# Optimization experiments

Hardware: AMD Instinct MI355X
Metric: run time of the kernel (lower is better)

Reference implementation:

```python
import math
import jax, jax.numpy as jnp
from jax import lax
import numpy as np

D_MODEL = 2048
BATCH = 16
SEQ = 2048
DEPTH = 1
DEC_BATCH = 8
DEC_SEQ = 64
PAST_LEN = 1024

CHUNK = 64
Q_BLOCK = 128
N_MEM = 256
EPS = 1e-6
SSD_D_INNER = D_MODEL
SSD_HEAD_DIM = 64
SSD_HEADS = SSD_D_INNER // SSD_HEAD_DIM
SSD_GROUPS = 4
SSD_D_STATE = 128
SSD_CONV = 4
SSD_CONV_CH = SSD_D_INNER + 2 * SSD_GROUPS * SSD_D_STATE
FOX_HEADS = 16
FOX_HEAD_DIM = 128
FOX_WIDTH = FOX_HEADS * FOX_HEAD_DIM
FORGET_BIAS_INIT = 3.0
MEM_HEADS = 4
MEM_HEAD_DIM = 512
MEM_WIDTH = MEM_HEADS * MEM_HEAD_DIM
SIZES = [SSD_D_INNER, SSD_CONV_CH, SSD_HEADS, FOX_WIDTH, FOX_WIDTH, FOX_WIDTH, FOX_WIDTH, FOX_HEADS,
         MEM_WIDTH, MEM_WIDTH, D_MODEL, D_MODEL, D_MODEL]
IN_WIDTH = sum(SIZES)
SPLITS = [int(v) for v in np.cumsum(SIZES)[:-1]]


def rmsnorm(x, g):
    xf = x.astype(jnp.float32)
    y = xf * lax.rsqrt(jnp.mean(xf * xf, axis=-1, keepdims=True) + EPS)
    return (y * g.astype(jnp.float32)).astype(x.dtype)


def causal_conv(x_pad, w, b):
    T = x_pad.shape[1] - (SSD_CONV - 1)
    out = b
    for i in range(SSD_CONV):
        out = out + x_pad[:, i:i + T] * w[i]
    return out


def ssd_scan(x, dt, A, Bm, Cm, h0, chunk):
    f32 = jnp.float32
    b, T, H, P = x.shape
    G, N = Bm.shape[2], Bm.shape[3]
    J = H // G
    nc = T // chunk
    xc = x.astype(f32).reshape(b, nc, chunk, G, J, P)
    Bc = Bm.astype(f32).reshape(b, nc, chunk, G, N)
    Cc = Cm.astype(f32).reshape(b, nc, chunk, G, N)
    dtc = dt.reshape(b, nc, chunk, G, J)
    acum = jnp.cumsum(dtc * A.reshape(G, J), axis=2)
    tri = (jnp.arange(chunk)[:, None] >= jnp.arange(chunk)[None, :])[:, :, None, None]
    diff = acum[:, :, :, None] - acum[:, :, None]
    ldec = jnp.exp(jnp.where(tri, diff, -jnp.inf))
    cb = jnp.einsum('bclgn,bcsgn->bclsg', Cc, Bc)
    m = cb[..., None] * ldec * dtc[:, :, None]
    y_diag = jnp.einsum('bclsgj,bcsgjp->bclgjp', m, xc)
    w_end = jnp.exp(acum[:, :, -1:] - acum) * dtc
    states = jnp.einsum('bcsgn,bcsgjp->bcgjpn', Bc, xc * w_end[..., None])
    chunk_dec = jnp.exp(acum[:, :, -1])

    def step(h, inp):
        dec, st = inp
        return h * dec[..., None, None] + st, h

    h_init = h0.astype(f32).reshape(b, G, J, P, N)
    h_final, h_in = lax.scan(step, h_init, (jnp.moveaxis(chunk_dec, 1, 0), jnp.moveaxis(states, 1, 0)))
    h_in = jnp.moveaxis(h_in, 0, 1)
    y_off = jnp.einsum('bclgn,bcgjpn->bclgjp', Cc, h_in) * jnp.exp(acum)[..., None]
    y = (y_diag + y_off).reshape(b, T, H, P)
    return y, h_final.reshape(b, H, P, N)


def fox_attend(q, k, v, cq, ck, q_pos, k_pos):
    s = jnp.einsum('bqhd,bkhd->bhqk', q, k).astype(jnp.float32) * (FOX_HEAD_DIM ** -0.5)
    s = s + jnp.transpose(cq, (0, 2, 1))[..., None] - jnp.transpose(ck, (0, 2, 1))[:, :, None, :]
    mask = k_pos[None, :] <= q_pos[:, None]
    p = jax.nn.softmax(jnp.where(mask, s, -jnp.inf), axis=-1).astype(v.dtype)
    return jnp.einsum('bhqk,bkhd->bqhd', p, v)


def mem_kv(mem, g_mem, w_mem_kv):
    b = mem.shape[0]
    kv = rmsnorm(mem, g_mem) @ w_mem_kv
    k, v = jnp.split(kv, [MEM_WIDTH], axis=-1)
    return (k.reshape(b, N_MEM, MEM_HEADS, MEM_HEAD_DIM), v.reshape(b, N_MEM, MEM_HEADS, MEM_HEAD_DIM))


def mem_attend(q, k, v):
    s = jnp.einsum('bqhd,bkhd->bhqk', q, k).astype(jnp.float32) * (MEM_HEAD_DIM ** -0.5)
    p = jax.nn.softmax(s, axis=-1).astype(v.dtype)
    return jnp.einsum('bhqk,bkhd->bqhd', p, v)


def mixer_layer(x, conv_buf, h0, k_past, v_past, logf_past, mem_k, mem_v,
                g_norm, w_in, w_conv, b_conv, dt_bias, a_log, d_skip, g_ssd_out, b_forget,
                w_o_ssd, w_o_fox, w_o_mem, w_out, ssd_chunk, q_block):
    f32 = jnp.float32
    b, T, _ = x.shape
    P = k_past.shape[1]
    h = rmsnorm(x, g_norm)
    u = h @ w_in
    z, xbc, dt_raw, fq, fk, fv, fg, ff, mq, mg, gs, gf, gm = jnp.split(u, SPLITS, axis=-1)

    xbc_pad = jnp.concatenate([conv_buf.astype(xbc.dtype), xbc], axis=1)
    new_conv = xbc_pad[:, -(SSD_CONV - 1):]
    xbc_c = jax.nn.silu(causal_conv(xbc_pad, w_conv, b_conv))
    xs, Bm, Cm = jnp.split(xbc_c, [SSD_D_INNER, SSD_D_INNER + SSD_GROUPS * SSD_D_STATE], axis=-1)
    dt = jax.nn.softplus(dt_raw.astype(f32) + dt_bias.astype(f32))
    A = -jnp.exp(a_log.astype(f32))
    xh = xs.reshape(b, T, SSD_HEADS, SSD_HEAD_DIM)
    y, h_final = ssd_scan(xh, dt, A, Bm.reshape(b, T, SSD_GROUPS, SSD_D_STATE),
                          Cm.reshape(b, T, SSD_GROUPS, SSD_D_STATE), h0, ssd_chunk)
    y = (y + d_skip.astype(f32)[:, None] * xh.astype(f32)).reshape(b, T, SSD_D_INNER).astype(x.dtype)
    y_ssd = rmsnorm(y * jax.nn.silu(z), g_ssd_out)

    q = fq.reshape(b, T, FOX_HEADS, FOX_HEAD_DIM)
    k_new = fk.reshape(b, T, FOX_HEADS, FOX_HEAD_DIM)
    v_new = fv.reshape(b, T, FOX_HEADS, FOX_HEAD_DIM)
    logf_new = jax.nn.log_sigmoid(ff.astype(f32) + b_forget.astype(f32))
    k_all = jnp.concatenate([k_past.astype(k_new.dtype), k_new], axis=1)
    v_all = jnp.concatenate([v_past.astype(v_new.dtype), v_new], axis=1)
    c_all = jnp.cumsum(jnp.concatenate([logf_past.astype(f32), logf_new], axis=1), axis=1)
    k_pos = jnp.arange(P + T)
    q_pos = P + jnp.arange(T)
    cq = c_all[:, P:]
    if q_block is None:
        o = fox_attend(q, k_all, v_all, cq, c_all, q_pos, k_pos)
    else:
        nb = T // q_block
        qb = q.reshape(b, nb, q_block, FOX_HEADS, FOX_HEAD_DIM).transpose(1, 0, 2, 3, 4)
        cqb = cq.reshape(b, nb, q_block, FOX_HEADS).transpose(1, 0, 2, 3)
        pb = q_pos.reshape(nb, q_block)
        o = lax.map(lambda a: fox_attend(a[0], k_all, v_all, a[1], c_all, a[2], k_pos), (qb, cqb, pb))
        o = o.transpose(1, 0, 2, 3, 4)
    y_fox = o.reshape(b, T, FOX_WIDTH) * jax.nn.silu(fg)

    om = mem_attend(mq.reshape(b, T, MEM_HEADS, MEM_HEAD_DIM), mem_k.astype(mq.dtype), mem_v.astype(mq.dtype))
    y_mem = om.reshape(b, T, MEM_WIDTH) * jax.nn.silu(mg)

    merged = (jax.nn.sigmoid(gs) * (y_ssd @ w_o_ssd) + jax.nn.sigmoid(gf) * (y_fox @ w_o_fox)
              + jax.nn.sigmoid(gm) * (y_mem @ w_o_mem))
    x_out = x + merged @ w_out
    return x_out, new_conv, h_final, k_new, v_new, logf_new


def setup_inputs(seed: int = 0) -> dict:
    key = jax.random.key(seed)
    ks = jax.random.split(key, 32)
    f32 = jnp.float32

    def nrm(k, shape, scale):
        return jax.random.normal(k, shape, f32) * scale

    L = DEPTH
    dt0 = jnp.exp(jax.random.uniform(ks[14], (L, SSD_HEADS), f32, math.log(1e-3), math.log(1e-1)))
    return {
        'x_prompt': nrm(ks[0], (BATCH, SEQ, D_MODEL), 1.0),
        'x_sample': nrm(ks[1], (DEC_BATCH, DEC_SEQ, D_MODEL), 1.0),
        'mem_prompt': nrm(ks[2], (BATCH, N_MEM, D_MODEL), 1.0),
        'cache_fox_k': nrm(ks[3], (L, DEC_BATCH, PAST_LEN, FOX_HEADS, FOX_HEAD_DIM), 1.0),
        'cache_fox_v': nrm(ks[4], (L, DEC_BATCH, PAST_LEN, FOX_HEADS, FOX_HEAD_DIM), 1.0),
        'cache_fox_logf': jax.nn.log_sigmoid(FORGET_BIAS_INIT + nrm(ks[5], (L, DEC_BATCH, PAST_LEN, FOX_HEADS), 1.0)),
        'state_ssd': nrm(ks[6], (L, DEC_BATCH, SSD_HEADS, SSD_HEAD_DIM, SSD_D_STATE), 0.1),
        'state_ssd_conv': nrm(ks[7], (L, DEC_BATCH, SSD_CONV - 1, SSD_CONV_CH), 1.0),
        'cache_mem_k': nrm(ks[8], (L, DEC_BATCH, N_MEM, MEM_HEADS, MEM_HEAD_DIM), 1.0),
        'cache_mem_v': nrm(ks[9], (L, DEC_BATCH, N_MEM, MEM_HEADS, MEM_HEAD_DIM), 1.0),
        'g_norm': 1.0 + nrm(ks[10], (L, D_MODEL), 0.01),
        'w_in': nrm(ks[11], (L, D_MODEL, IN_WIDTH), D_MODEL ** -0.5),
        'w_conv': nrm(ks[12], (L, SSD_CONV, SSD_CONV_CH), SSD_CONV ** -0.5),
        'b_conv': nrm(ks[13], (L, SSD_CONV_CH), 0.01),
        'dt_bias': dt0 + jnp.log(-jnp.expm1(-dt0)),
        'a_log': jnp.log(jax.random.uniform(ks[15], (L, SSD_HEADS), f32, 1.0, 16.0)),
        'd_skip': 1.0 + nrm(ks[16], (L, SSD_HEADS), 0.01),
        'g_ssd_out': 1.0 + nrm(ks[17], (L, SSD_D_INNER), 0.01),
        'b_forget': FORGET_BIAS_INIT + nrm(ks[18], (L, FOX_HEADS), 0.5),
        'g_mem': 1.0 + nrm(ks[19], (L, D_MODEL), 0.01),
        'w_mem_kv': nrm(ks[20], (L, D_MODEL, 2 * MEM_WIDTH), D_MODEL ** -0.5),
        'w_o_ssd': nrm(ks[21], (L, SSD_D_INNER, D_MODEL), SSD_D_INNER ** -0.5),
        'w_o_fox': nrm(ks[22], (L, FOX_WIDTH, D_MODEL), FOX_WIDTH ** -0.5),
        'w_o_mem': nrm(ks[23], (L, MEM_WIDTH, D_MODEL), MEM_WIDTH ** -0.5),
        'w_out': nrm(ks[24], (L, D_MODEL, D_MODEL), D_MODEL ** -0.5),
        'g_final': 1.0 + nrm(ks[25], (D_MODEL,), 0.01),
    }


def reference(x_prompt, x_sample, mem_prompt, cache_fox_k, cache_fox_v, cache_fox_logf, state_ssd,
              state_ssd_conv, cache_mem_k, cache_mem_v, g_norm, w_in, w_conv, b_conv, dt_bias, a_log,
              d_skip, g_ssd_out, b_forget, g_mem, w_mem_kv, w_o_ssd, w_o_fox, w_o_mem, w_out, g_final):
    f32 = jnp.float32
    xp, xs = x_prompt, x_sample
    bp = xp.shape[0]
    fk_p, fv_p, fl_p, ssd_p, conv_p, mk_p, mv_p = [], [], [], [], [], [], []
    fk_s, fv_s, fl_s, ssd_s, conv_s = [], [], [], [], []
    for l in range(DEPTH):
        lw = (g_norm[l], w_in[l], w_conv[l], b_conv[l], dt_bias[l], a_log[l], d_skip[l], g_ssd_out[l],
              b_forget[l], w_o_ssd[l], w_o_fox[l], w_o_mem[l], w_out[l])
        mk, mv = mem_kv(mem_prompt, g_mem[l], w_mem_kv[l])
        xp, c_new, h_new, k_new, v_new, lf_new = mixer_layer(
            xp, jnp.zeros((bp, SSD_CONV - 1, SSD_CONV_CH), xp.dtype),
            jnp.zeros((bp, SSD_HEADS, SSD_HEAD_DIM, SSD_D_STATE), f32),
            jnp.zeros((bp, 0, FOX_HEADS, FOX_HEAD_DIM), xp.dtype),
            jnp.zeros((bp, 0, FOX_HEADS, FOX_HEAD_DIM), xp.dtype),
            jnp.zeros((bp, 0, FOX_HEADS), f32), mk, mv, *lw, CHUNK, Q_BLOCK)
        fk_p.append(k_new); fv_p.append(v_new); fl_p.append(lf_new)
        ssd_p.append(h_new); conv_p.append(c_new); mk_p.append(mk); mv_p.append(mv)
        xs, c_new, h_new, k_new, v_new, lf_new = mixer_layer(
            xs, state_ssd_conv[l], state_ssd[l], cache_fox_k[l], cache_fox_v[l], cache_fox_logf[l],
            cache_mem_k[l], cache_mem_v[l], *lw, xs.shape[1], None)
        fk_s.append(k_new); fv_s.append(v_new); fl_s.append(lf_new)
        ssd_s.append(h_new); conv_s.append(c_new)
# ... rest of the reference not shown
```

## Files before the change

kernel.hip:

```cpp
#include <hip/hip_runtime.h>
#include <hip/hip_cooperative_groups.h>
#include <cstdio>
#include <cstdint>
namespace cg = cooperative_groups;

#define LAS __attribute__((address_space(3)))
#define DI __device__ __forceinline__
typedef unsigned short bf16_t;
typedef short bf16x8 __attribute__((ext_vector_type(8)));
typedef short s16x4 __attribute__((ext_vector_type(4)));
typedef float f32x4 __attribute__((ext_vector_type(4)));
typedef float f32x16 __attribute__((ext_vector_type(16)));
typedef unsigned u32x4 __attribute__((ext_vector_type(4)));
typedef unsigned u32x2 __attribute__((ext_vector_type(2)));

constexpr int DM = 2048;
constexpr int MP = 32768, MS = 512, MT = MP + MS, MPADR = MT + 256;
constexpr int NIN = 23808;
constexpr int LDS_BYTES = 147456;
constexpr float EPS = 1e-6f;

constexpr long O_YP = 0;
constexpr long O_YS = 67108864L;
constexpr long O_FKP = O_YS + 1048576L;
constexpr long O_FVP = O_FKP + 67108864L;
constexpr long O_FLP = O_FVP + 67108864L;
constexpr long O_SSDP = O_FLP + 524288L;
constexpr long O_CONVP = O_SSDP + 4194304L;
constexpr long O_MKP = O_CONVP + 147456L;
constexpr long O_MVP = O_MKP + 8388608L;
constexpr long O_FKS = O_MVP + 8388608L;
constexpr long O_FVS = O_FKS + 1048576L;
constexpr long O_FLS = O_FVS + 1048576L;
constexpr long O_SSDS = O_FLS + 8192L;
constexpr long O_CONVS = O_SSDS + 2097152L;

constexpr size_t al256(size_t x) { return (x + 255) & ~(size_t)255; }
constexpr size_t W_CTL = 0;
constexpr size_t W_R1 = 4096;
constexpr size_t W_RM = al256(W_R1 + (size_t)MT * 4);
constexpr size_t W_RS = al256(W_RM + 4096 * 4);
constexpr size_t W_XB = al256(W_RS + (size_t)MT * 4);
constexpr size_t W_MB = al256(W_XB + (size_t)MT * DM * 2);
constexpr size_t W_WIN = al256(W_MB + (size_t)4096 * DM * 2);
constexpr size_t W_WMEM = al256(W_WIN + (size_t)NIN * DM * 2);
constexpr size_t W_WO = al256(W_WMEM + (size_t)4096 * DM * 2);
constexpr size_t W_WOUT = al256(W_WO + (size_t)2048 * 6144 * 2);
constexpr size_t W_ZB = al256(W_WOUT + (size_t)2048 * 2048 * 2);
constexpr size_t W_XBCP = al256(W_ZB + (size_t)MT * DM * 2);
constexpr size_t W_XBCS = al256(W_XBCP + (size_t)16 * 2051 * 3072 * 2);
constexpr size_t W_DT = al256(W_XBCS + (size_t)8 * 67 * 3072 * 2);
constexpr size_t W_FQ = al256(W_DT + (size_t)MT * 32 * 4);
constexpr size_t W_FK = al256(W_FQ + (size_t)MPADR * DM * 2);
constexpr size_t W_FV = al256(W_FK + (size_t)MP * DM * 2);
constexpr size_t W_KS = al256(W_FV + (size_t)MP * DM * 2);
constexpr size_t W_VS = al256(W_KS + (size_t)8 * 1088 * DM * 2);
constexpr size_t W_FG = al256(W_VS + (size_t)8 * 1088 * DM * 2);
constexpr size_t W_MQ = al256(W_FG + (size_t)MPADR * DM * 2);
constexpr size_t W_MG = al256(W_MQ + (size_t)MPADR * DM * 2);
constexpr size_t W_G3 = al256(W_MG + (size_t)MT * DM * 2);
constexpr size_t W_LFT = al256(W_G3 + (size_t)MT * 6144 * 2);
constexpr size_t W_LFS = al256(W_LFT + (size_t)256 * 2048 * 4);
constexpr size_t W_MKP = al256(W_LFS + (size_t)128 * 1088 * 4);
constexpr size_t W_VTP = al256(W_MKP + (size_t)4096 * DM * 2);
constexpr size_t W_MKS = al256(W_VTP + (size_t)4096 * DM * 2);
constexpr size_t W_VTS = al256(W_MKS + (size_t)2048 * DM * 2);
constexpr size_t W_PM = al256(W_VTS + (size_t)2048 * DM * 2);
constexpr size_t W_PSUM = al256(W_PM + (size_t)MPADR * 1024 * 2);
constexpr size_t W_Y3 = al256(W_PSUM + (size_t)MT * 16 * 4);
constexpr size_t W_SSQP = al256(W_Y3 + (size_t)MT * 6144 * 2);
constexpr size_t W_MRG = al256(W_SSQP + (size_t)MT * 32 * 4);
constexpr size_t W_PARTO = al256(W_MRG + (size_t)MT * DM * 2);
constexpr size_t W_TMP = al256(W_PARTO + (size_t)MT * 32 * 4);
constexpr size_t W_END = al256(W_TMP + (size_t)MT * DM * 4);

struct Params { const float* in[26]; float* out; unsigned char* ws; };

DI unsigned pk2(float lo, float hi) { unsigned r; asm volatile("v_cvt_pk_bf16_f32 %0, %1, %2" : "=v"(r) : "v"(lo), "v"(hi)); return r; }
DI float bf2f(unsigned short b) { return __uint_as_float(((unsigned)b) << 16); }
DI float bflo(unsigned w) { return __uint_as_float(w << 16); }
DI float bfhi(unsigned w) { return __uint_as_float(w & 0xffff0000u); }
DI float sigmoidf_(float x) { return 1.f / (1.f + __expf(-x)); }
DI float siluf_(float x) { return x / (1.f + __expf(-x)); }
DI float softplusf_(float x) { return x > 20.f ? x : log1pf(__expf(x)); }
DI float wave_sum(float v) {
#pragma unroll
  for (int o = 1; o < 64; o <<= 1) v += __shfl_xor(v, o);
  return v;
}
DI bf16x8 pack8(f32x4 a, f32x4 b) {
  u32x4 w = {pk2(a[0], a[1]), pk2(a[2], a[3]), pk2(b[0], b[1]), pk2(b[2], b[3])};
  return __builtin_bit_cast(bf16x8, w);
}
DI bf16x8 cat8(u32x2 lo, u32x2 hi) { u32x4 w = {lo[0], lo[1], hi[0], hi[1]}; return __builtin_bit_cast(bf16x8, w); }
#define MFMA16(a, b, c) __builtin_amdgcn_mfma_f32_16x16x32_bf16((a), (b), (c), 0, 0, 0)

namespace pg8 {
constexpr int BM = 256, BK = 64, HALF = 128, HTB = HALF * BK * 2, STAGE_BYTES = 8 * HTB, NXCD = 8, WGM = 8;
DI int lds_byte(int r, int c) { const int st = (r >> 4) * 2 + (c >> 5), rr = r & 15, cc = c & 31, ob = rr * 64 + cc * 2; return st * 1024 + (ob ^ (((ob >> 9) & 1) << 5)); }
DI void stage_rc(int b, int& R, int& C) { const int st = b / 1024, sb = b % 1024, swz = sb ^ (((sb >> 9) & 1) << 5); R = (st >> 1) * 16 + swz / 64; C = (st & 1) * 32 + (swz % 64) / 2; }

struct Unit { const char* A; const char* B; int row0, col0, kind, nvalid, aux; };
struct Gemm { int lda, ldb, K; };

DI void tile_order(int L, int nM, int nN, int& pm, int& pn) {
  const int nwg = nM * nN; int wgid = L;
  { const int q = nwg / NXCD, r = nwg % NXCD, xcd = wgid % NXCD, off = wgid / NXCD; wgid = (xcd < r ? xcd * (q + 1) : r * (q + 1) + (xcd - r) * q) + off; }
  const int nig = WGM * nN, gid = wgid / nig, fm = gid * WGM, gsz = (nM - fm) < WGM ? (nM - fm) : WGM;
  pm = fm + ((wgid % nig) % gsz); pn = (wgid % nig) / gsz;
}

template <class Epi, class Sched>
DI void gemm_phase(LAS unsigned char* lds, const Gemm g, const Sched& S, const Epi& E) {
  int tid = threadIdx.x; asm volatile("" : "+v"(tid));
  const int wid = __builtin_amdgcn_readfirstlane(tid >> 6), lane = tid & 63, wr = wid >> 2, wc = wid & 3, fr = lane & 15, fq = lane >> 4;
  int K = g.K; asm volatile("" : "+s"(K));
  const int nt = K / BK;
  unsigned voffA[2], voffB[2];
#pragma unroll
  for (int i = 0; i < 2; ++i) { int R, C; stage_rc(tid * 16 + i * 8192, R, C);
    voffA[i] = (unsigned)(R * g.lda + C) * 2u; voffB[i] = (unsigned)(R * g.ldb + C) * 2u; }
  const size_t kstep = (size_t)(BK * 2);
  const size_t hstepA = (size_t)HALF * g.lda * 2, hstepB = (size_t)HALF * g.ldb * 2;
  const unsigned ldsw = (unsigned)wid * 1024u;
  const int aoff = lds_byte(wr * 64 + fr, fq * 8), boff = lds_byte(wc * 32 + fr, fq * 8);
#define PG8_SA(b, h) (((b) * 2 + (h)) * HTB)
#define PG8_SB(b, h) ((4 + (b) * 2 + (h)) * HTB)
#define PG8_STAGE(bufoff, gbase, voff) do { _Pragma("unroll") for (int _i = 0; _i < 2; ++_i) \
        __builtin_amdgcn_global_load_lds((const unsigned*)((const char*)(gbase) + (voff)[_i]), (LAS unsigned*)(lds + (bufoff) + ldsw + _i * 8192), 16, 0, 0); } while (0)
#define PG8_LDA(dst, b, h) do { _Pragma("unroll") for (int m = 0; m < 4; ++m) _Pragma("unroll") for (int k = 0; k < 2; ++k) dst[m][k] = *(const LAS bf16x8*)(lds + PG8_SA(b, h) + aoff + m * 2048 + k * 1024); } while (0)
#define PG8_LDB(dst, b, h) do { _Pragma("unroll") for (int n = 0; n < 2; ++n) _Pragma("unroll") for (int k = 0; k < 2; ++k) dst[n][k] = *(const LAS bf16x8*)(lds + PG8_SB(b, h) + boff + n * 2048 + k * 1024); } while (0)
#define PG8_MMA(ai, bj, At, Bt) do { __builtin_amdgcn_s_setprio(1); _Pragma("unroll") for (int m = 0; m < 4; ++m) _Pragma("unroll") for (int n = 0; n < 2; ++n) _Pragma("unroll") for (int k = 0; k < 2; ++k) \
        acc[ai][bj][m][n] = __builtin_amdgcn_mfma_f32_16x16x32_bf16(Bt[n][k], At[m][k], acc[ai][bj][m][n], 0, 0, 0); __builtin_amdgcn_s_setprio(0); } while (0)
#define PG8_WAIT_V(n) asm volatile("s_waitcnt vmcnt(" #n ")" ::: "memory")
#define PG8_WAIT_L(n) asm volatile("s_waitcnt lgkmcnt(" #n ")" ::: "memory")
#define PG8_BAR __builtin_amdgcn_s_barrier()
#define PG8_SCHED __builtin_amdgcn_sched_barrier(0)
  Unit cur, nxt; int ui = 0;
  if (!S.next(0, cur)) return;
  f32x4 acc[2][2][4][2];
#pragma unroll
  for (int a = 0; a < 2; ++a)
#pragma unroll
    for (int b = 0; b < 2; ++b)
#pragma unroll
      for (int m = 0; m < 4; ++m)
#pragma unroll
        for (int n = 0; n < 2; ++n) acc[a][b][m][n] = (f32x4){0.f, 0.f, 0.f, 0.f};
  bf16x8 At[4][2], B0[2][2], B1[2][2];
  const char* cA = cur.A; const char* cB = cur.B;
  PG8_STAGE(PG8_SB(0, 0), cB, voffB); PG8_STAGE(PG8_SA(0, 0), cA, voffA); PG8_STAGE(PG8_SB(0, 1), cB + hstepB, voffB); PG8_STAGE(PG8_SA(0, 1), cA + hstepA, voffA);
  if (wr == 1) PG8_BAR;
  PG8_WAIT_V(4); PG8_BAR;
  PG8_STAGE(PG8_SB(1, 0), cB + kstep, voffB); PG8_STAGE(PG8_SA(1, 0), cA + kstep, voffA); PG8_STAGE(PG8_SB(1, 1), cB + hstepB + kstep, voffB);
  PG8_WAIT_V(6); PG8_BAR;
  for (;;) {
    const bool has_next = S.next(ui + 1, nxt);
// ... 568 lines not shown
        __syncthreads();                                                                                                      \
        if ((t) + 1 < NT) { VMW(); SWRITE_H(SB); }                                                                          \
        RESC(alX); __syncthreads(); } while (0)
  for (int t = 1; t + 1 < NT; t += 2) {
    HALF_STEP(pB0, pB1, mnB, alB, pA0, pA1, alA, t, 1, 0, 0);
    HALF_STEP(pA0, pA1, mnA, alA, pB0, pB1, alB, t + 1, 0, 1, 1);
  }
  const bool even = (NT & 1) == 0;
  if (even) { SBAR(); qkt<1>(pB0, pB1, K_lds, tab + KBASE(NT - 1), r32, hi, S.qr); SBAR(); }
  const BlockRef nxt = (Ln < NFOX) ? fox_decode(P, Ln) : cur;
  SLOAD_H(nxt.K, nxt.V, 0); SBAR();
  unsigned qoff; { int l2 = lane; asm volatile("" : "+v"(l2)); qoff = (unsigned)((wid * QBLK + (l2 & 31)) * LD + (l2 >> 5) * 8); }
#pragma unroll
  for (int d0 = 0; d0 < 8; ++d0) S.qr[d0] = load8(nxt.Q + qoff + d0 * 16);
  SBAR();
  finishSM(pA0, pA1, alA, l_reg, pa0, pa1, pa2, pa3); SBAR();
  pv_tile<0>(o, vb0, pa0, pa1, pa2, pa3);
  if (even) { MASKT(pB0, pB1, NT - 1); partialSM(pB0, pB1, m_reg, mnB, alB); __syncthreads(); RESC(alB);
    finishSM(pB0, pB1, alB, l_reg, pa0, pa1, pa2, pa3); SBAR(); pv_tile<1>(o, vb0, pa0, pa1, pa2, pa3); }
  SBAR(); SEAM_K0();
  if (hi == 0) li_l[r32] = l_reg; asm volatile("s_waitcnt lgkmcnt(0)" ::: "memory");
  { int lane_o = lane; asm volatile("" : "+v"(lane_o));
    LAS char* stg = lds + OSTG_OFF + wid * 8448;
    const int rw = lane_o >> 4, cw = (lane_o & 15) * 8; const int r32 = lane_o & 31, hi = lane_o >> 5;
#pragma unroll
    for (int half = 0; half < 2; ++half) {
#pragma unroll
      for (int rr = 0; rr < 8; ++rr) { const int r = half * 8 + rr; const int orow = crow(r, hi); const float rl = __builtin_amdgcn_rcpf(li_l[orow]);
#pragma unroll
        for (int d0 = 0; d0 < 4; ++d0) *(LAS float*)(stg + (orow - 16 * half) * 528 + (d0 * 32 + r32) * 4) = o[d0][r] * rl; }
      asm volatile("s_waitcnt lgkmcnt(0)" ::: "memory");
#pragma unroll
      for (int i = 0; i < 4; ++i) { const int lr = i * 4 + rw; const int brow = wid * QBLK + half * 16 + lr;
        const f32x4 v0 = *(const LAS f32x4*)(stg + lr * 528 + cw * 4), v1 = *(const LAS f32x4*)(stg + lr * 528 + cw * 4 + 16);
        const u32x4 gw = *(const u32x4*)(cur.G + (unsigned)(brow * LD + cw));
        u32x4 ow; ow[0] = pk2(v0[0] * bflo(gw[0]), v0[1] * bfhi(gw[0])); ow[1] = pk2(v0[2] * bflo(gw[1]), v0[3] * bfhi(gw[1]));
        ow[2] = pk2(v1[0] * bflo(gw[2]), v1[1] * bfhi(gw[2])); ow[3] = pk2(v1[2] * bflo(gw[3]), v1[3] * bfhi(gw[3]));
        if (brow < cur.nvalid) *(u32x4*)(cur.O + (unsigned)(brow * LDO + cw)) = ow; }
      asm volatile("s_waitcnt lgkmcnt(0)" ::: "memory");
    } }
  __syncthreads();
#undef RESC
#undef KBASE
#undef MASKT
#undef SEAM_K0
#undef HALF_STEP
}
#undef ROW
#undef VMW
#undef VMWN
#undef SLOAD_H
#undef SWRITE_HK
#undef SWRITE_HV
#undef SWRITE_H
DI void build_bias(const float* src, int nkeys, LAS char* lds) {
  LAS float* tab = (LAS float*)(lds + TAB_OFF); LAS float* wsum = tab + 2048;
  int tid = threadIdx.x; asm volatile("" : "+v"(tid));
  const int lane = tid & 63, wid = tid >> 6;
  f32x4 v = {0.f, 0.f, 0.f, 0.f}; if (tid * 4 < nkeys) v = *(const f32x4*)(src + tid * 4);
  const float s0 = v[0], s1 = s0 + v[1], s2 = s1 + v[2], s3 = s2 + v[3];
  float incl = s3;
#pragma unroll
  for (int o = 1; o < 64; o <<= 1) { const int sl = lane >= o ? lane - o : lane;
    const float t = __int_as_float(__builtin_amdgcn_ds_bpermute(sl * 4, __float_as_int(incl))); if (lane >= o) incl += t; }
  if (lane == 63) wsum[wid] = incl;
  __syncthreads();
  float off = incl - s3;
  for (int w = 0; w < wid; ++w) off += wsum[w];
  const float kk = -11.313708498984761f;
  f32x4 o = {(off + s0) * kk, (off + s1) * kk, (off + s2) * kk, (off + s3) * kk};
  *(LAS f32x4*)(tab + tid * 4) = o;
  __syncthreads();
}
}

DI int fetch_item(unsigned* ctr, LAS char* lds) {
  volatile LAS int* slot = (volatile LAS int*)(lds + LDS_BYTES - 64);
  __syncthreads();
  if (threadIdx.x == 0) *slot = (int)atomicAdd(ctr, 1u);
  __syncthreads();
  return __builtin_amdgcn_readfirstlane(*slot);
}

DI void ssd_item(const Params& P, LAS unsigned char* lds, int item) {
  unsigned char* ws = P.ws;
  int tid = threadIdx.x; asm volatile("" : "+v"(tid));
  const int wid = __builtin_amdgcn_readfirstlane(tid >> 6), lane = tid & 63, r16 = lane & 15, q = lane >> 4;
  const bool sample = item >= 64; const int i2 = sample ? item - 64 : item; const int b = i2 >> 2, g = i2 & 3;
  const int nch = sample ? 1 : 32;
  const bf16_t* xbc = sample ? (const bf16_t*)(ws + W_XBCS) + (size_t)b * 67 * 3072 : (const bf16_t*)(ws + W_XBCP) + (size_t)b * 2051 * 3072;
  const size_t rowbase = sample ? (size_t)MP + b * 64 : (size_t)b * 2048;
  const int h = g * 8 + wid;
  const float A_h = -__expf(P.in[15][h]), dsk = P.in[16][h];
  const float* DT = (const float*)(ws + W_DT); const bf16_t* ZB = (const bf16_t*)(ws + W_ZB); bf16_t* Y3 = (bf16_t*)(ws + W_Y3); float* SSQP = (float*)(ws + W_SSQP);
  LAS unsigned char* Bs = lds; LAS unsigned char* Cs = lds + 17408; LAS unsigned char* BT = lds + 34816;
  LAS unsigned char* XT = lds + 53248 + wid * 9216;
  LAS float* acum_l = (LAS float*)(lds + 126976 + wid * 768); LAS float* dtv_l = acum_l + 64; LAS float* wend_l = acum_l + 128;
  f32x4 hT[8][4];
#pragma unroll
  for (int nt = 0; nt < 8; ++nt)
#pragma unroll
    for (int pt = 0; pt < 4; ++pt) {
      if (sample) hT[nt][pt] = *(const f32x4*)(P.in[6] + ((size_t)(b * 32 + h) * 64 + pt * 16 + r16) * 128 + nt * 16 + 4 * q);
      else hT[nt][pt] = (f32x4){0.f, 0.f, 0.f, 0.f};
    }
  const float* wconv = P.in[12]; const float* bconv = P.in[13];
  const int chx = h * 64 + lane;
  const float wx0 = wconv[chx], wx1 = wconv[3072 + chx], wx2 = wconv[2 * 3072 + chx], wx3 = wconv[3 * 3072 + chx], bx = bconv[chx];
  const int chn = tid & 255, th = tid >> 8; const bool isB = chn < 128;
  const int ch2 = isB ? 2048 + g * 128 + chn : 2560 + g * 128 + (chn - 128);
  const float wb0 = wconv[ch2], wb1 = wconv[3072 + ch2], wb2 = wconv[2 * 3072 + ch2], wb3 = wconv[3 * 3072 + ch2], bb = bconv[ch2];
  for (int c = 0; c < nch; ++c) {
    const int t0 = c * 64;
    float cdec;
    { const float dtl = DT[(rowbase + t0 + lane) * 32 + h]; float ac = dtl * A_h;
#pragma unroll
      for (int o = 1; o < 64; o <<= 1) { const float t = __shfl_up(ac, o); if (lane >= o) ac += t; }
      const float tot = __shfl(ac, 63);
      acum_l[lane] = ac; dtv_l[lane] = dtl; wend_l[lane] = __expf(tot - ac) * dtl; cdec = __expf(tot); }
    { const bf16_t* xp = xbc + (size_t)t0 * 3072 + chx;
      float r0 = bf2f(xp[0]), r1 = bf2f(xp[3072]), r2 = bf2f(xp[2 * 3072]);
#pragma unroll
      for (int s8 = 0; s8 < 8; ++s8) { float o[8];
#pragma unroll
        for (int i = 0; i < 8; ++i) { const float r3 = bf2f(xp[(size_t)(3 + s8 * 8 + i) * 3072]);
          o[i] = siluf_(bx + wx0 * r0 + wx1 * r1 + wx2 * r2 + wx3 * r3); r0 = r1; r1 = r2; r2 = r3; }
        u32x4 w = {pk2(o[0], o[1]), pk2(o[2], o[3]), pk2(o[4], o[5]), pk2(o[6], o[7])};
        *(LAS u32x4*)(XT + lane * 144 + s8 * 16) = w; } }
    __syncthreads();
    { const bf16_t* bp = xbc + (size_t)(t0 + th * 32) * 3072 + ch2;
      float r0 = bf2f(bp[0]), r1 = bf2f(bp[3072]), r2 = bf2f(bp[2 * 3072]);
#pragma unroll
      for (int s8 = 0; s8 < 4; ++s8) { float o[8];
#pragma unroll
        for (int i = 0; i < 8; ++i) { const float r3 = bf2f(bp[(size_t)(3 + s8 * 8 + i) * 3072]);
          o[i] = siluf_(bb + wb0 * r0 + wb1 * r1 + wb2 * r2 + wb3 * r3); r0 = r1; r1 = r2; r2 = r3; }
        u32x4 w = {pk2(o[0], o[1]), pk2(o[2], o[3]), pk2(o[4], o[5]), pk2(o[6], o[7])};
        const int sb = th * 32 + s8 * 8;
        if (isB) { *(LAS u32x4*)(BT + chn * 144 + sb * 2) = w;
#pragma unroll
          for (int i = 0; i < 8; ++i) *(LAS bf16_t*)(Bs + (sb + i) * 272 + chn * 2) = (bf16_t)((i & 1) ? (w[i >> 1] >> 16) : (w[i >> 1] & 0xffff)); }
        else {
#pragma unroll
          for (int i = 0; i < 8; ++i) *(LAS bf16_t*)(Cs + (sb + i) * 272 + (chn - 128) * 2) = (bf16_t)((i & 1) ? (w[i >> 1] >> 16) : (w[i >> 1] & 0xffff)); }
      } }
    __syncthreads();
    for (int lt = 0; lt < 4; ++lt) {
      const int l = lt * 16 + r16;
      f32x4 y[4];
#pragma unroll
      for (int pt = 0; pt < 4; ++pt) y[pt] = (f32x4){0.f, 0.f, 0.f, 0.f};
#pragma unroll
      for (int np = 0; np < 4; ++np) {
        const u32x2 clo = *(const LAS u32x2*)(Cs + l * 272 + (32 * np + 4 * q) * 2), chi = *(const LAS u32x2*)(Cs + l * 272 + (32 * np + 16 + 4 * q) * 2);
        const bf16x8 bfrag = cat8(clo, chi);
#pragma unroll
        for (int pt = 0; pt < 4; ++pt) y[pt] = MFMA16(pack8(hT[2 * np][pt], hT[2 * np + 1][pt]), bfrag, y[pt]);
      }
      const float al = acum_l[l]; const float el = __expf(al);
#pragma unroll
      for (int pt = 0; pt < 4; ++pt) y[pt] *= el;
      const int nsp = (lt >> 1) + 1;
      for (int sp = 0; sp < nsp; ++sp) {
        f32x4 cb0 = {0.f, 0.f, 0.f, 0.f}, cb1 = {0.f, 0.f, 0.f, 0.f};
#pragma unroll
        for (int ks = 0; ks < 4; ++ks) {
          const bf16x8 cf = *(const LAS bf16x8*)(Cs + l * 272 + (32 * ks + 8 * q) * 2);
          const bf16x8 b0 = *(const LAS bf16x8*)(Bs + (32 * sp + r16) * 272 + (32 * ks + 8 * q) * 2);
          const bf16x8 b1 = *(const LAS bf16x8*)(Bs + (32 * sp + 16 + r16) * 272 + (32 * ks + 8 * q) * 2);
          cb0 = MFMA16(b0, cf, cb0); cb1 = MFMA16(b1, cf, cb1);
        }
        const int s0 = 32 * sp + 4 * q, s1 = s0 + 16;
        const f32x4 as0 = *(const LAS f32x4*)(acum_l + s0), as1 = *(const LAS f32x4*)(acum_l + s1);
        const f32x4 d0 = *(const LAS f32x4*)(dtv_l + s0), d1 = *(const LAS f32x4*)(dtv_l + s1);
        f32x4 m0, m1;
#pragma unroll
        for (int e = 0; e < 4; ++e) {
          m0[e] = (s0 + e <= l) ? cb0[e] * __expf(al - as0[e]) * d0[e] : 0.f;
          m1[e] = (s1 + e <= l) ? cb1[e] * __expf(al - as1[e]) * d1[e] : 0.f;
        }
        const bf16x8 mfrag = pack8(m0, m1);
#pragma unroll
        for (int pt = 0; pt < 4; ++pt) { const int p = pt * 16 + r16;
          const u32x2 xlo = *(const LAS u32x2*)(XT + p * 144 + s0 * 2), xhi = *(const LAS u32x2*)(XT + p * 144 + s1 * 2);
          y[pt] = MFMA16(cat8(xlo, xhi), mfrag, y[pt]); }
      }
      const size_t row = rowbase + t0 + l;
      float ssq = 0.f;
#pragma unroll
      for (int pt = 0; pt < 4; ++pt) { const int p0 = pt * 16 + 4 * q;
        const f32x4 zz = ld_bf4(ZB + row * 2048 + h * 64 + p0);
        f32x4 v;
#pragma unroll
        for (int e = 0; e < 4; ++e) { const float xv = bf2f(*(const LAS bf16_t*)(XT + (p0 + e) * 144 + l * 2));
          v[e] = (y[pt][e] + dsk * xv) * zz[e]; ssq += v[e] * v[e]; }
        st_bf4(Y3 + row * 6144 + h * 64 + p0, v); }
      ssq += __shfl_xor(ssq, 16); ssq += __shfl_xor(ssq, 32);
      if (q == 0) SSQP[row * 32 + h] = ssq;
    }
#pragma unroll
    for (int nt = 0; nt < 8; ++nt)
#pragma unroll
      for (int pt = 0; pt < 4; ++pt) hT[nt][pt] *= cdec;
#pragma unroll
    for (int ks = 0; ks < 2; ++ks) {
      bf16x8 bfr[4];
      const f32x4 w0 = *(const LAS f32x4*)(wend_l + 32 * ks + 8 * q), w1 = *(const LAS f32x4*)(wend_l + 32 * ks + 8 * q + 4);
#pragma unroll
      for (int pt = 0; pt < 4; ++pt) { const int p = pt * 16 + r16;
        const u32x4 xr = *(const LAS u32x4*)(XT + p * 144 + (32 * ks + 8 * q) * 2);
        const f32x4 a = {bflo(xr[0]) * w0[0], bfhi(xr[0]) * w0[1], bflo(xr[1]) * w0[2], bfhi(xr[1]) * w0[3]};
        const f32x4 bq = {bflo(xr[2]) * w1[0], bfhi(xr[2]) * w1[1], bflo(xr[3]) * w1[2], bfhi(xr[3]) * w1[3]};
        bfr[pt] = pack8(a, bq); }
#pragma unroll
      for (int nt = 0; nt < 8; ++nt) { const bf16x8 af = *(const LAS bf16x8*)(BT + (nt * 16 + r16) * 144 + (32 * ks + 8 * q) * 2);
#pragma unroll
        for (int pt = 0; pt < 4; ++pt) hT[nt][pt] = MFMA16(af, bfr[pt], hT[nt][pt]); }
    }
  }
  float* so = P.out + (sample ? O_SSDS : O_SSDP) + (size_t)(b * 32 + h) * 8192;
#pragma unroll
  for (int nt = 0; nt < 8; ++nt)
#pragma unroll
    for (int pt = 0; pt < 4; ++pt) *(f32x4*)(so + (size_t)(pt * 16 + r16) * 128 + nt * 16 + 4 * q) = hT[nt][pt];
  __syncthreads();
}

__global__ __launch_bounds__(512) void mk_forward(Params Parg) {
#if defined(__HIP_DEVICE_COMPILE__)
  extern __shared__ __attribute__((aligned(16))) unsigned char lds_raw[];
  LAS unsigned char* lds = (LAS unsigned char*)lds_raw;
  cg::grid_group grid = cg::this_grid();
  const int G = gridDim.x, cblk = blockIdx.x;
  typedef __attribute__((address_space(4))) const Params* KP;
  const KP kp = (KP)__builtin_amdgcn_kernarg_segment_ptr();
#define PHASE_PARAMS() KP kq_ = kp; asm volatile("" : "+s"(kq_)); const Params P = *kq_; unsigned char* ws = P.ws; (void)ws
#ifndef PH
#define PH 255
#endif
  if (PH & 1) { PHASE_PARAMS(); phase0(P, lds); }
  grid.sync();
  if (PH & 2) { PHASE_PARAMS();
    SchedP1 S; S.c = cblk; S.G = G; S.XB = (const char*)(ws + W_XB); S.WIN = (const char*)(ws + W_WIN); S.MB = (const char*)(ws + W_MB); S.WMEM = (const char*)(ws + W_WMEM);
    EpiIn E; E.P = P; pg8::Gemm g; g.lda = 2048; g.ldb = 2048; g.K = 2048;
    pg8::gemm_phase(lds, g, S, E); }
  grid.sync();
  if (PH & 4) { PHASE_PARAMS();
    SchedS S; S.c = cblk; S.G = G; S.MQ = (const char*)(ws + W_MQ); S.MKP = (const char*)(ws + W_MKP); S.MKS = (const char*)(ws + W_MKS);
    EpiS E; E.P = P; pg8::Gemm g; g.lda = 2048; g.ldb = 2048; g.K = 512;
    pg8::gemm_phase(lds, g, S, E); }
  if (PH & 8) { PHASE_PARAMS(); unsigned* ctl = (unsigned*)(ws + W_CTL);
    for (;;) { const int it = fetch_item(ctl + 0, (LAS char*)lds_raw); if (it >= 96) break; ssd_item(P, lds, it); } }
  if (PH & 16) { PHASE_PARAMS(); unsigned* ctl = (unsigned*)(ws + W_CTL);
    LAS char* l8 = (LAS char*)lds_raw;
    int L = fetch_item(ctl + 16, l8);
    if (L < fa::NFOX) {
      fa::BlockRef cur = fa::fox_decode(P, L);
      fa::Seam S;
      fa::build_bias(cur.lf, cur.nkeys, l8);
      fa::fox_prime(cur, l8, S);
      for (;;) {
        const int Ln = fetch_item(ctl + 16, l8);
        fa::fox_block(cur, Ln, P, l8, S);
        if (Ln >= fa::NFOX) break;
        cur = fa::fox_decode(P, Ln);
        fa::build_bias(cur.lf, cur.nkeys, l8);
      }
    }
  }
  grid.sync();
  if (PH & 32) { PHASE_PARAMS();
    { const float* SSQP = (const float*)(ws + W_SSQP); float* RS = (float*)(ws + W_RS);
      int tid = threadIdx.x; asm volatile("" : "+v"(tid));
      for (int r = cblk * 512 + tid; r < MT; r += G * 512) { float s = 0.f;
#pragma unroll
        for (int j = 0; j < 8; ++j) { const f32x4 v = *(const f32x4*)(SSQP + (size_t)r * 32 + 4 * j); s += (v[0] + v[1]) + (v[2] + v[3]); }
        RS[r] = rsqrtf(s * (1.f / 2048.f) + EPS); } }
    SchedPV S; S.c = cblk; S.G = G; S.PM = (const char*)(ws + W_PM); S.VTP = (const char*)(ws + W_VTP); S.VTS = (const char*)(ws + W_VTS);
    EpiPV E; E.P = P; pg8::Gemm g; g.lda = 1024; g.ldb = 256; g.K = 256;
    pg8::gemm_phase(lds, g, S, E); }
  grid.sync();
  if (PH & 64) { PHASE_PARAMS();
    SchedMerge S; S.c = cblk; S.G = G; S.A = (const char*)(ws + W_Y3); S.B = (const char*)(ws + W_WO);
    EpiMerge E; E.P = P; pg8::Gemm g; g.lda = 6144; g.ldb = 6144; g.K = 2048;
    pg8::gemm_phase(lds, g, S, E); }
  grid.sync();
  if (PH & 128) { PHASE_PARAMS();
    SchedTile S; S.c = cblk; S.G = G; S.nM = 130; S.nN = 8; S.A = (const char*)(ws + W_MRG); S.B = (const char*)(ws + W_WOUT); S.astep = (size_t)256 * 2048 * 2; S.bstep = (size_t)256 * 2048 * 2;
    EpiOut E; E.P = P; pg8::Gemm g; g.lda = 2048; g.ldb = 2048; g.K = 2048;
    pg8::gemm_phase(lds, g, S, E); }
  grid.sync();
  { PHASE_PARAMS();
    const float* PARTO = (const float*)(ws + W_PARTO); const float* gf = P.in[25];
    int tid = threadIdx.x; asm volatile("" : "+v"(tid)); const int wid = tid >> 6, lane = tid & 63;
    for (int r = cblk * 8 + wid; r < MT; r += G * 8) {
      const float pv = lane < 32 ? PARTO[(size_t)r * 32 + lane] : 0.f;
      const float sc = rsqrtf(wave_sum(pv) * (1.f / 2048.f) + EPS);
      f32x4* y = (f32x4*)(P.out + (size_t)r * 2048) + lane; const f32x4* gv = (const f32x4*)gf + lane;
#pragma unroll
      for (int j = 0; j < 8; ++j) { f32x4 v = y[64 * j]; const f32x4 gg = gv[64 * j]; y[64 * j] = v * sc * gg; }
    } }
#endif
}

extern "C" void kernel_launch(void* const* d_in, const int* in_sizes, int n_in,
                              void* d_out, int out_size, void* d_ws, size_t ws_size,
                              hipStream_t stream) {
  static int grid = 0;
  if (grid == 0) {
    int dev = 0, cus = 0, per_cu = 0;
    (void)hipGetDevice(&dev);
    (void)hipDeviceGetAttribute(&cus, hipDeviceAttributeMultiprocessorCount, dev);
    (void)hipFuncSetAttribute((const void*)mk_forward, hipFuncAttributeMaxDynamicSharedMemorySize, LDS_BYTES);
    (void)hipOccupancyMaxActiveBlocksPerMultiprocessor(&per_cu, (const void*)mk_forward, 512, LDS_BYTES);
    if (per_cu < 1) per_cu = 1;
    grid = cus * per_cu;
    if (ws_size < W_END) { fprintf(stderr, "workspace too small: %zu < %zu\n", ws_size, (size_t)W_END); grid = -1; }
  }
  if (grid < 0) return;
  Params p{};
  for (int i = 0; i < 26; ++i) p.in[i] = (const float*)d_in[i];
  p.out = (float*)d_out; p.ws = (unsigned char*)d_ws;
  void* args[] = {&p};
  hipError_t e = hipLaunchCooperativeKernel((const void*)mk_forward, dim3(grid), dim3(512), args, LDS_BYTES, stream);
  if (e != hipSuccess) fprintf(stderr, "cooperative launch failed: %s (grid %d)\n", hipGetErrorString(e), grid);
}
```

Measured before the change: 7.891 ms.

## Precompute SSD causal conv into pre-transposed workspace buffers before scan phase

Adds a grid-wide conv_pass after the input projection. It computes the depthwise conv plus SiLU once for all x/B/C channels and writes them into pre-transposed layouts (XCT, BCN, BTT). The SSD scan items then only load these tiles and copy them into LDS, instead of recomputing the conv per head-group with scalar bf16 loads, and the z loads are hoisted ahead of the MFMA loop. The cost is extra global-memory traffic for the intermediate buffers, plus a new grid.sync that stops the SSD items from overlapping the preceding memory GEMM phase. Debug DUPMASK repeat loops are also added but are off by default.

```diff
diff --git a/kernel.hip b/kernel.hip
--- a/kernel.hip
+++ b/kernel.hip
@@ -72,7 +72,10 @@
 constexpr size_t W_MRG = al256(W_SSQP + (size_t)MT * 32 * 4);
 constexpr size_t W_PARTO = al256(W_MRG + (size_t)MT * DM * 2);
 constexpr size_t W_TMP = al256(W_PARTO + (size_t)MT * 32 * 4);
-constexpr size_t W_END = al256(W_TMP + (size_t)MT * DM * 4);
+constexpr size_t W_XCT = al256(W_TMP + (size_t)MT * DM * 4);
+constexpr size_t W_BCN = al256(W_XCT + (size_t)520 * 32 * 4096 * 2);
+constexpr size_t W_BTT = al256(W_BCN + (size_t)MT * 1024 * 2);
+constexpr size_t W_END = al256(W_BTT + (size_t)520 * 4 * 8192 * 2);
 
 struct Params { const float* in[26]; float* out; unsigned char* ws; };
 
@@ -807,6 +810,65 @@
   return __builtin_amdgcn_readfirstlane(*slot);
 }
 
+
+DI void conv_pass(const Params& P) {
+  unsigned char* ws = P.ws;
+  int tid = threadIdx.x; asm volatile("" : "+v"(tid));
+  const float* wconv = P.in[12]; const float* bconv = P.in[13];
+  bf16_t* XCT = (bf16_t*)(ws + W_XCT); bf16_t* BCN = (bf16_t*)(ws + W_BCN); bf16_t* BTT = (bf16_t*)(ws + W_BTT);
+  const int lane = tid & 63, wv = blockIdx.x * 8 + (tid >> 6), NWV = gridDim.x * 8;
+  const int tg = lane & 7, ccl = lane >> 3;
+  for (int it = wv; it < 520 * 48; it += NWV) {
+    const int cidx = it / 48, ccg = it - cidx * 48; const int cc = ccg * 8 + ccl; const int ch = cc * 8;
+    const bool sample = cidx >= 512; const int b = sample ? cidx - 512 : cidx >> 5, c = sample ? 0 : cidx & 31;
+    const bf16_t* xbc = sample ? (const bf16_t*)(ws + W_XBCS) + (size_t)b * 67 * 3072 : (const bf16_t*)(ws + W_XBCP) + (size_t)b * 2051 * 3072;
+    const size_t rowbase = sample ? (size_t)MP + b * 64 : (size_t)b * 2048;
+    const int t0 = c * 64 + tg * 8;
+    u32x4 raw[11];
+#pragma unroll
+    for (int j = 0; j < 11; ++j) raw[j] = *(const u32x4*)(xbc + (size_t)(t0 + j) * 3072 + ch);
+    f32x4 wv4[4][2], bv[2];
+#pragma unroll
+    for (int i = 0; i < 4; ++i) { wv4[i][0] = *(const f32x4*)(wconv + i * 3072 + ch); wv4[i][1] = *(const f32x4*)(wconv + i * 3072 + ch + 4); }
+    bv[0] = *(const f32x4*)(bconv + ch); bv[1] = *(const f32x4*)(bconv + ch + 4);
+    unsigned op[8][4];
+    u32x4 on[8];
+    float prev[8];
+#pragma unroll
+    for (int j = 0; j < 8; ++j) {
+      float o[8];
+#pragma unroll
+      for (int e = 0; e < 8; ++e) { float a = bv[e >> 2][e & 3];
+#pragma unroll
+        for (int i = 0; i < 4; ++i) { const unsigned w = raw[j + i][e >> 1]; const float xv = (e & 1) ? bfhi(w) : bflo(w); a += wv4[i][e >> 2][e & 3] * xv; }
+        o[e] = siluf_(a); }
+      on[j][0] = pk2(o[0], o[1]); on[j][1] = pk2(o[2], o[3]); on[j][2] = pk2(o[4], o[5]); on[j][3] = pk2(o[6], o[7]);
+      if (j & 1) {
+#pragma unroll
+        for (int e = 0; e < 8; ++e) op[e][j >> 1] = pk2(prev[e], o[e]);
+      } else {
+#pragma unroll
+        for (int e = 0; e < 8; ++e) prev[e] = o[e];
+      }
+    }
+    if (ch < 2048) { const int h = ch >> 6, p0 = ch & 63;
+      bf16_t* dst = XCT + ((size_t)(cidx * 32 + h) * 64 + p0) * 64 + tg * 8;
+#pragma unroll
+      for (int e = 0; e < 8; ++e) { u32x4 w = {op[e][0], op[e][1], op[e][2], op[e][3]}; *(u32x4*)(dst + e * 64) = w; }
+    } else {
+      const int cb = ch - 2048;
+      bf16_t* dn = BCN + (rowbase + t0) * 1024 + cb;
+#pragma unroll
+      for (int j = 0; j < 8; ++j) *(u32x4*)(dn + (size_t)j * 1024) = on[j];
+      if (cb < 512) { const int g = cb >> 7, n0 = cb & 127;
+        bf16_t* dt_ = BTT + ((size_t)(cidx * 4 + g) * 128 + n0) * 64 + tg * 8;
+#pragma unroll
+        for (int e = 0; e < 8; ++e) { u32x4 w = {op[e][0], op[e][1], op[e][2], op[e][3]}; *(u32x4*)(dt_ + e * 64) = w; }
+      }
+    }
+  }
+}
+
 DI void ssd_item(const Params& P, LAS unsigned char* lds, int item) {
   unsigned char* ws = P.ws;
   int tid = threadIdx.x; asm volatile("" : "+v"(tid));
@@ -829,49 +891,42 @@
       if (sample) hT[nt][pt] = *(const f32x4*)(P.in[6] + ((size_t)(b * 32 + h) * 64 + pt * 16 + r16) * 128 + nt * 16 + 4 * q);
       else hT[nt][pt] = (f32x4){0.f, 0.f, 0.f, 0.f};
     }
-  const float* wconv = P.in[12]; const float* bconv = P.in[13];
-  const int chx = h * 64 + lane;
-  const float wx0 = wconv[chx], wx1 = wconv[3072 + chx], wx2 = wconv[2 * 3072 + chx], wx3 = wconv[3 * 3072 + chx], bx = bconv[chx];
-  const int chn = tid & 255, th = tid >> 8; const bool isB = chn < 128;
-  const int ch2 = isB ? 2048 + g * 128 + chn : 2560 + g * 128 + (chn - 128);
-  const float wb0 = wconv[ch2], wb1 = wconv[3072 + ch2], wb2 = wconv[2 * 3072 + ch2], wb3 = wconv[3 * 3072 + ch2], bb = bconv[ch2];
+  const bf16_t* XCT = (const bf16_t*)(ws + W_XCT); const bf16_t* BCN = (const bf16_t*)(ws + W_BCN); const bf16_t* BTT = (const bf16_t*)(ws + W_BTT);
   for (int c = 0; c < nch; ++c) {
     const int t0 = c * 64;
+    const int cidx = sample ? 512 + b : b * 32 + c;
+    const float dtl = DT[(rowbase + t0 + lane) * 32 + h];
+    u32x4 rx[8], rb[2], rc[2], rt[2];
+    { const bf16_t* xs = XCT + (size_t)(cidx * 32 + h) * 4096;
+#pragma unroll
+      for (int j = 0; j < 8; ++j) rx[j] = *(const u32x4*)(xs + (j * 64 + lane) * 8);
+      const bf16_t* bts = BTT + (size_t)(cidx * 4 + g) * 8192;
+#pragma unroll
+      for (int j = 0; j < 2; ++j) { const int id = tid + 512 * j; const int s = id >> 4, k = id & 15;
+        rb[j] = *(const u32x4*)(BCN + (rowbase + t0 + s) * 1024 + g * 128 + k * 8);
+        rc[j] = *(const u32x4*)(BCN + (rowbase + t0 + s) * 1024 + 512 + g * 128 + k * 8);
+        rt[j] = *(const u32x4*)(bts + id * 8); } }
     float cdec;
-    { const float dtl = DT[(rowbase + t0 + lane) * 32 + h]; float ac = dtl * A_h;
+    { float ac = dtl * A_h;
 #pragma unroll
       for (int o = 1; o < 64; o <<= 1) { const float t = __shfl_up(ac, o); if (lane >= o) ac += t; }
       const float tot = __shfl(ac, 63);
       acum_l[lane] = ac; dtv_l[lane] = dtl; wend_l[lane] = __expf(tot - ac) * dtl; cdec = __expf(tot); }
-    { const bf16_t* xp = xbc + (size_t)t0 * 3072 + chx;
-      float r0 = bf2f(xp[0]), r1 = bf2f(xp[3072]), r2 = bf2f(xp[2 * 3072]);
-#pragma unroll
-      for (int s8 = 0; s8 < 8; ++s8) { float o[8];
-#pragma unroll
-        for (int i = 0; i < 8; ++i) { const float r3 = bf2f(xp[(size_t)(3 + s8 * 8 + i) * 3072]);
-          o[i] = siluf_(bx + wx0 * r0 + wx1 * r1 + wx2 * r2 + wx3 * r3); r0 = r1; r1 = r2; r2 = r3; }
-        u32x4 w = {pk2(o[0], o[1]), pk2(o[2], o[3]), pk2(o[4], o[5]), pk2(o[6], o[7])};
-        *(LAS u32x4*)(XT + lane * 144 + s8 * 16) = w; } }
+#pragma unroll
+    for (int j = 0; j < 8; ++j) { const int e8 = j * 64 + lane; *(LAS u32x4*)(XT + (e8 >> 3) * 144 + (e8 & 7) * 16) = rx[j]; }
     __syncthreads();
-    { const bf16_t* bp = xbc + (size_t)(t0 + th * 32) * 3072 + ch2;
-      float r0 = bf2f(bp[0]), r1 = bf2f(bp[3072]), r2 = bf2f(bp[2 * 3072]);
-#pragma unroll
-      for (int s8 = 0; s8 < 4; ++s8) { float o[8];
-#pragma unroll
-        for (int i = 0; i < 8; ++i) { const float r3 = bf2f(bp[(size_t)(3 + s8 * 8 + i) * 3072]);
-          o[i] = siluf_(bb + wb0 * r0 + wb1 * r1 + wb2 * r2 + wb3 * r3); r0 = r1; r1 = r2; r2 = r3; }
-        u32x4 w = {pk2(o[0], o[1]), pk2(o[2], o[3]), pk2(o[4], o[5]), pk2(o[6], o[7])};
-        const int sb = th * 32 + s8 * 8;
-        if (isB) { *(LAS u32x4*)(BT + chn * 144 + sb * 2) = w;
-#pragma unroll
-          for (int i = 0; i < 8; ++i) *(LAS bf16_t*)(Bs + (sb + i) * 272 + chn * 2) = (bf16_t)((i & 1) ? (w[i >> 1] >> 16) : (w[i >> 1] & 0xffff)); }
-        else {
-#pragma unroll
-          for (int i = 0; i < 8; ++i) *(LAS bf16_t*)(Cs + (sb + i) * 272 + (chn - 128) * 2) = (bf16_t)((i & 1) ? (w[i >> 1] >> 16) : (w[i >> 1] & 0xffff)); }
-      } }
+#pragma unroll
+    for (int j = 0; j < 2; ++j) { const int id = tid + 512 * j;
+      *(LAS u32x4*)(Bs + (id >> 4) * 272 + (id & 15) * 16) = rb[j];
+      *(LAS u32x4*)(Cs + (id >> 4) * 272 + (id & 15) * 16) = rc[j];
+      *(LAS u32x4*)(BT + (id >> 3) * 144 + (id & 7) * 16) = rt[j]; }
     __syncthreads();
     for (int lt = 0; lt < 4; ++lt) {
       const int l = lt * 16 + r16;
+      const size_t row = rowbase + t0 + l;
+      u32x2 zraw[4];
+#pragma unroll
+      for (int pt = 0; pt < 4; ++pt) zraw[pt] = *(const u32x2*)(ZB + row * 2048 + h * 64 + pt * 16 + 4 * q);
       f32x4 y[4];
 #pragma unroll
       for (int pt = 0; pt < 4; ++pt) y[pt] = (f32x4){0.f, 0.f, 0.f, 0.f};
@@ -910,11 +965,10 @@
           const u32x2 xlo = *(const LAS u32x2*)(XT + p * 144 + s0 * 2), xhi = *(const LAS u32x2*)(XT + p * 144 + s1 * 2);
           y[pt] = MFMA16(cat8(xlo, xhi), mfrag, y[pt]); }
       }
-      const size_t row = rowbase + t0 + l;
       float ssq = 0.f;
 #pragma unroll
       for (int pt = 0; pt < 4; ++pt) { const int p0 = pt * 16 + 4 * q;
-        const f32x4 zz = ld_bf4(ZB + row * 2048 + h * 64 + p0);
+        const f32x4 zz = {bflo(zraw[pt][0]), bfhi(zraw[pt][0]), bflo(zraw[pt][1]), bfhi(zraw[pt][1])};
         f32x4 v;
 #pragma unroll
         for (int e = 0; e < 4; ++e) { const float xv = bf2f(*(const LAS bf16_t*)(XT + (p0 + e) * 144 + l * 2));
@@ -963,20 +1017,29 @@
 #ifndef PH
 #define PH 255
 #endif
+#ifndef DUPMASK
+#define DUPMASK 0
+#endif
+  for (int rep0_ = 0; rep0_ < ((DUPMASK & 1) ? 2 : 1); ++rep0_)
   if (PH & 1) { PHASE_PARAMS(); phase0(P, lds); }
   grid.sync();
+  for (int rep_ = 0; rep_ < ((DUPMASK & 2) ? 2 : 1); ++rep_)
   if (PH & 2) { PHASE_PARAMS();
     SchedP1 S; S.c = cblk; S.G = G; S.XB = (const char*)(ws + W_XB); S.WIN = (const char*)(ws + W_WIN); S.MB = (const char*)(ws + W_MB); S.WMEM = (const char*)(ws + W_WMEM);
     EpiIn E; E.P = P; pg8::Gemm g; g.lda = 2048; g.ldb = 2048; g.K = 2048;
     pg8::gemm_phase(lds, g, S, E); }
   grid.sync();
+  { PHASE_PARAMS(); conv_pass(P); }
+  for (int rep_ = 0; rep_ < ((DUPMASK & 4) ? 2 : 1); ++rep_) {
+  if (rep_) grid.sync();
   if (PH & 4) { PHASE_PARAMS();
     SchedS S; S.c = cblk; S.G = G; S.MQ = (const char*)(ws + W_MQ); S.MKP = (const char*)(ws + W_MKP); S.MKS = (const char*)(ws + W_MKS);
     EpiS E; E.P = P; pg8::Gemm g; g.lda = 2048; g.ldb = 2048; g.K = 512;
     pg8::gemm_phase(lds, g, S, E); }
-  if (PH & 8) { PHASE_PARAMS(); unsigned* ctl = (unsigned*)(ws + W_CTL);
+  if (!rep_) grid.sync();
+  if (PH & 8) { PHASE_PARAMS(); unsigned* ctl = (unsigned*)(ws + W_CTL) + rep_ * 32;
     for (;;) { const int it = fetch_item(ctl + 0, (LAS char*)lds_raw); if (it >= 96) break; ssd_item(P, lds, it); } }
-  if (PH & 16) { PHASE_PARAMS(); unsigned* ctl = (unsigned*)(ws + W_CTL);
+  if (PH & 16) { PHASE_PARAMS(); unsigned* ctl = (unsigned*)(ws + W_CTL) + rep_ * 32;
     LAS char* l8 = (LAS char*)lds_raw;
     int L = fetch_item(ctl + 16, l8);
     if (L < fa::NFOX) {
@@ -993,7 +1056,9 @@
       }
     }
   }
+  }
   grid.sync();
+  for (int rep3_ = 0; rep3_ < ((DUPMASK & 32) ? 2 : 1); ++rep3_)
   if (PH & 32) { PHASE_PARAMS();
     { const float* SSQP = (const float*)(ws + W_SSQP); float* RS = (float*)(ws + W_RS);
       int tid = threadIdx.x; asm volatile("" : "+v"(tid));
@@ -1005,11 +1070,13 @@
     EpiPV E; E.P = P; pg8::Gemm g; g.lda = 1024; g.ldb = 256; g.K = 256;
     pg8::gemm_phase(lds, g, S, E); }
   grid.sync();
+  for (int rep4_ = 0; rep4_ < ((DUPMASK & 64) ? 2 : 1); ++rep4_)
   if (PH & 64) { PHASE_PARAMS();
     SchedMerge S; S.c = cblk; S.G = G; S.A = (const char*)(ws + W_Y3); S.B = (const char*)(ws + W_WO);
     EpiMerge E; E.P = P; pg8::Gemm g; g.lda = 6144; g.ldb = 6144; g.K = 2048;
     pg8::gemm_phase(lds, g, S, E); }
   grid.sync();
+  for (int rep5_ = 0; rep5_ < ((DUPMASK & 128) ? 2 : 1); ++rep5_)
   if (PH & 128) { PHASE_PARAMS();
     SchedTile S; S.c = cblk; S.G = G; S.nM = 130; S.nN = 8; S.A = (const char*)(ws + W_MRG); S.B = (const char*)(ws + W_WOUT); S.astep = (size_t)256 * 2048 * 2; S.bstep = (size_t)256 * 2048 * 2;
     EpiOut E; E.P = P; pg8::Gemm g; g.lda = 2048; g.ldb = 2048; g.K = 2048;
```

Result: faster. 6.893 ms (-12.7%).
